# Optimization experiments

Hardware: AMD Instinct MI355X
Metric: run time of the kernel (lower is better)

## Reference

```python
"""One inference step of a hybrid decoder layer stack (DEPTH layers) serving a prompt group and a sample group with the same weights.

Each layer:
  mod = SiLU(c) @ w_ada + b_ada -> shift1, scale1, gate1, shift2, scale2, gate2 (per sequence)
  u = RMSNorm(x) * (1 + scale1) + shift1
  one combined input projection u @ w_in, columns partitioned into:
    short-conv branch A: B_a, C_a, h_a (each D_CONV_A)
    Mamba-2 branch B: z (D_INNER), xBC (D_XBC), dt (N_HEADS)
    branch gates: g_a, g_b (each D_MODEL)
  A: y_a = (B_a * conv3(C_a * h_a)) @ w_a_out                       (depthwise causal width-3 conv)
  B: xBC -> causal depthwise conv4 + SiLU -> x, B, C; chunked SSD scan (per-token exact);
     y = (ssd + D*x) * SiLU(z) -> group RMSNorm -> @ w_b_out
  x = x + gate1 * ((sigmoid(g_a) * y_a + sigmoid(g_b) * y_b) @ w_o)
  x = x + gate2 * (relu(RMSNorm(x) * (1 + scale2) + shift2) @ w_mlp1)^2 @ w_mlp2
Final RMSNorm.

Inputs:
  x_prompt (BATCH, SEQ, D_MODEL), x_sample (DEC_BATCH, DEC_SEQ, D_MODEL)
  c_prompt (BATCH, D_MODEL), c_sample (DEC_BATCH, D_MODEL)
  state_shortconv (DEPTH, DEC_BATCH, K_A-1, D_CONV_A)   last 2 conv-input rows of branch A
  state_ssm_conv  (DEPTH, DEC_BATCH, K_B-1, D_XBC)      last 3 pre-conv xBC rows of branch B
  state_ssm       (DEPTH, DEC_BATCH, N_HEADS, HEAD_DIM, D_STATE)  SSD recurrent state
  weights with a leading DEPTH axis, norm_f_g (D_MODEL,)
Output tuple:
  (y_prompt (BATCH, SEQ, D_MODEL), y_sample (DEC_BATCH, DEC_SEQ, D_MODEL),
   new_shortconv_prompt (DEPTH, BATCH, K_A-1, D_CONV_A), new_ssm_conv_prompt (DEPTH, BATCH, K_B-1, D_XBC),
   new_ssm_prompt (DEPTH, BATCH, N_HEADS, HEAD_DIM, D_STATE),
   new_shortconv_sample (DEPTH, DEC_BATCH, K_A-1, D_CONV_A), new_ssm_conv_sample (DEPTH, DEC_BATCH, K_B-1, D_XBC),
   new_ssm_sample (DEPTH, DEC_BATCH, N_HEADS, HEAD_DIM, D_STATE))
"""
import math
import jax, jax.numpy as jnp
from jax import lax
import numpy as np

D_MODEL = 1024
BATCH = 8
SEQ = 2048
DEPTH = 1
DEC_BATCH = 128
DEC_SEQ = 1

D_CONV_A = D_MODEL
K_A = 3
EXPAND = 2
D_INNER = EXPAND * D_MODEL
HEAD_DIM = 64
N_HEADS = D_INNER // HEAD_DIM
N_GROUPS = 4
HEADS_PER_GROUP = N_HEADS // N_GROUPS
D_STATE = 128
K_B = 4
CHUNK = 128
D_XBC = D_INNER + 2 * N_GROUPS * D_STATE
D_FF = 4 * D_MODEL
EPS = 1e-6

_SECTION_WIDTHS = [D_CONV_A, D_CONV_A, D_CONV_A, D_INNER, D_XBC, N_HEADS, D_MODEL, D_MODEL]
SPLIT_POINTS = [int(v) for v in np.cumsum(_SECTION_WIDTHS)[:-1]]
D_IN_PROJ = int(sum(_SECTION_WIDTHS))


def rmsnorm(x, g):
    xf = x.astype(jnp.float32)
    ms = jnp.mean(xf * xf, axis=-1, keepdims=True)
    return (xf * lax.rsqrt(ms + EPS) * g.astype(jnp.float32)).astype(x.dtype)


def group_rmsnorm(y, g):
    b, L, d = y.shape
    yf = y.astype(jnp.float32).reshape(b, L, N_GROUPS, d // N_GROUPS)
    ms = jnp.mean(yf * yf, axis=-1, keepdims=True)
    yn = (yf * lax.rsqrt(ms + EPS)).reshape(b, L, d)
    return (yn * g.astype(jnp.float32)).astype(y.dtype)


def causal_conv(u, prev, w, bias=None):
    K = w.shape[0]
    L = u.shape[1]
    full = jnp.concatenate([prev.astype(u.dtype), u], axis=1)
    out = full[:, 0:L] * w[0]
    for k in range(1, K):
        out = out + full[:, k:k + L] * w[k]
    if bias is not None:
        out = out + bias
    return out, full[:, L:]


def ssd(xh, dt, a, bm, cm, h0):
    b, L = xh.shape[0], xh.shape[1]
    q = min(CHUNK, L)
    nc = -(-L // q)
    pad = nc * q - L
    f32 = jnp.float32
    if pad:
        padt = lambda t: jnp.pad(t, [(0, 0), (0, pad)] + [(0, 0)] * (t.ndim - 2))
        xh, dt, bm, cm = padt(xh), padt(dt), padt(bm), padt(cm)
    G, R, P, N = N_GROUPS, HEADS_PER_GROUP, HEAD_DIM, D_STATE
    x = xh.reshape(b, nc, q, G, R, P).astype(f32)
    dtc = dt.reshape(b, nc, q, G, R)
    B = bm.reshape(b, nc, q, G, N).astype(f32)
    C = cm.reshape(b, nc, q, G, N).astype(f32)
    acs = jnp.cumsum(dtc * a.reshape(G, R), axis=2)
    acs_t = jnp.moveaxis(acs, 2, -1)
    seg = acs_t[..., :, None] - acs_t[..., None, :]
    causal = jnp.tril(jnp.ones((q, q), dtype=bool))
    lmat = jnp.exp(jnp.where(causal, seg, -jnp.inf))
    cb = jnp.einsum('bcqgn,bcsgn->bcgqs', C, B)
    wts = cb[:, :, :, None] * lmat * jnp.moveaxis(dtc, 2, -1)[..., None, :]
    y_diag = jnp.einsum('bcgrqs,bcsgrp->bcqgrp', wts, x)
    decay_end = jnp.exp(acs[:, :, -1:] - acs) * dtc
    states = jnp.einsum('bcsgn,bcsgr,bcsgrp->bcgrpn', B, decay_end, x)
    chunk_decay = jnp.exp(acs[:, :, -1])

    def step(h, inp):
        dec, st = inp
        return dec[..., None, None] * h + st, h

    h_last, h_in = lax.scan(step, h0.reshape(b, G, R, P, N).astype(f32),
                            (jnp.moveaxis(chunk_decay, 1, 0), jnp.moveaxis(states, 1, 0)))
    y_off = jnp.einsum('bcqgn,bcqgr,cbgrpn->bcqgrp', C, jnp.exp(acs), h_in)
    y = (y_diag + y_off).reshape(b, nc * q, N_HEADS, P)[:, :L]
    return y, h_last.reshape(b, N_HEADS, P, N)


def layer(x, c, st_a, st_bconv, st_ssm, w_ada, b_ada, norm1_g, w_in, conv_a_w, w_a_out,
          conv_b_w, conv_b_b, dt_bias, a_log, d_skip, ssm_norm_g, w_b_out, w_o,
          norm2_g, w_mlp1, w_mlp2):
    b_, L = x.shape[0], x.shape[1]
    mod = jax.nn.silu(c) @ w_ada + b_ada
    sh1, sc1, g1, sh2, sc2, g2 = jnp.split(mod[:, None, :], 6, axis=-1)
    u = rmsnorm(x, norm1_g) * (1 + sc1) + sh1
    proj = u @ w_in
    bgate, cgate, hval, z, xbc, dt_raw, ga, gb = jnp.split(proj, SPLIT_POINTS, axis=-1)
    conv_out, new_a = causal_conv(cgate * hval, st_a, conv_a_w)
    y_a = (bgate * conv_out) @ w_a_out
    xbc_c, new_bconv = causal_conv(xbc, st_bconv, conv_b_w, conv_b_b)
    xbc_c = jax.nn.silu(xbc_c)
    xs, bm, cm = jnp.split(xbc_c, [D_INNER, D_INNER + N_GROUPS * D_STATE], axis=-1)
    dt = jax.nn.softplus(dt_raw.astype(jnp.float32) + dt_bias.astype(jnp.float32))
    a = -jnp.exp(a_log.astype(jnp.float32))
    xh = xs.reshape(b_, L, N_HEADS, HEAD_DIM)
    y_s, new_ssm = ssd(xh, dt, a, bm.reshape(b_, L, N_GROUPS, D_STATE),
                       cm.reshape(b_, L, N_GROUPS, D_STATE), st_ssm)
    y_s = y_s + d_skip.astype(jnp.float32)[:, None] * xh.astype(jnp.float32)
    y_s = y_s.reshape(b_, L, D_INNER).astype(x.dtype) * jax.nn.silu(z)
    y_b = group_rmsnorm(y_s, ssm_norm_g) @ w_b_out
    merged = jax.nn.sigmoid(ga) * y_a + jax.nn.sigmoid(gb) * y_b
    x = x + g1 * (merged @ w_o)
    u2 = rmsnorm(x, norm2_g) * (1 + sc2) + sh2
    hmid = jnp.square(jax.nn.relu(u2 @ w_mlp1))
    x = x + g2 * (hmid @ w_mlp2)
    return x, new_a.astype(st_a.dtype), new_bconv.astype(st_bconv.dtype), new_ssm.astype(st_ssm.dtype)


def setup_inputs(seed: int = 0) -> dict:
    key = jax.random.key(seed)
    ks = jax.random.split(key, 32)
    f32 = jnp.float32

    def nrm(k, shape, scale):
        return jax.random.normal(k, shape, f32) * scale

    Ld = DEPTH
    dt0 = jnp.exp(jax.random.uniform(ks[10], (Ld, N_HEADS), f32, math.log(1e-3), math.log(1e-1)))
    return {
        'x_prompt': nrm(ks[0], (BATCH, SEQ, D_MODEL), 1.0),
        'x_sample': nrm(ks[1], (DEC_BATCH, DEC_SEQ, D_MODEL), 1.0),
        'c_prompt': nrm(ks[2], (BATCH, D_MODEL), 1.0),
        'c_sample': nrm(ks[3], (DEC_BATCH, D_MODEL), 1.0),
        'state_shortconv': nrm(ks[4], (Ld, DEC_BATCH, K_A - 1, D_CONV_A), 1.0),
        'state_ssm_conv': nrm(ks[5], (Ld, DEC_BATCH, K_B - 1, D_XBC), 1.0),
        'state_ssm': nrm(ks[6], (Ld, DEC_BATCH, N_HEADS, HEAD_DIM, D_STATE), 0.5),
        'w_ada': nrm(ks[7], (Ld, D_MODEL, 6 * D_MODEL), 0.5 * D_MODEL ** -0.5),
        'b_ada': nrm(ks[8], (Ld, 6 * D_MODEL), 0.02),
        'norm1_g': 1.0 + nrm(ks[9], (Ld, D_MODEL), 0.05),
        'w_in': nrm(ks[11], (Ld, D_MODEL, D_IN_PROJ), D_MODEL ** -0.5),
        'conv_a_w': nrm(ks[12], (Ld, K_A, D_CONV_A), K_A ** -0.5),
        'w_a_out': nrm(ks[13], (Ld, D_CONV_A, D_MODEL), D_CONV_A ** -0.5),
        'conv_b_w': nrm(ks[14], (Ld, K_B, D_XBC), K_B ** -0.5),
        'conv_b_b': nrm(ks[15], (Ld, D_XBC), 0.02),
        'dt_bias': dt0 + jnp.log(-jnp.expm1(-dt0)),
        'a_log': jnp.log(jax.random.uniform(ks[16], (Ld, N_HEADS), f32, 1.0, 16.0)),
        'd_skip': 1.0 + nrm(ks[17], (Ld, N_HEADS), 0.1),
        'ssm_norm_g': 1.0 + nrm(ks[18], (Ld, D_INNER), 0.05),
        'w_b_out': nrm(ks[19], (Ld, D_INNER, D_MODEL), D_INNER ** -0.5),
        'w_o': nrm(ks[20], (Ld, D_MODEL, D_MODEL), D_MODEL ** -0.5),
        'norm2_g': 1.0 + nrm(ks[21], (Ld, D_MODEL), 0.05),
        'w_mlp1': nrm(ks[22], (Ld, D_MODEL, D_FF), D_MODEL ** -0.5),
        'w_mlp2': nrm(ks[23], (Ld, D_FF, D_MODEL), D_FF ** -0.5),
        'norm_f_g': 1.0 + nrm(ks[24], (D_MODEL,), 0.05),
    }


def reference(x_prompt, x_sample, c_prompt, c_sample, state_shortconv, state_ssm_conv, state_ssm,
              w_ada, b_ada, norm1_g, w_in, conv_a_w, w_a_out, conv_b_w, conv_b_b, dt_bias, a_log,
              d_skip, ssm_norm_g, w_b_out, w_o, norm2_g, w_mlp1, w_mlp2, norm_f_g):
    yp, ys = x_prompt, x_sample
    bp = x_prompt.shape[0]
    pa, pbc, ps, sa, sbc, ss = [], [], [], [], [], []
    for l in range(DEPTH):
        lw = (w_ada[l], b_ada[l], norm1_g[l], w_in[l], conv_a_w[l], w_a_out[l], conv_b_w[l],
              conv_b_b[l], dt_bias[l], a_log[l], d_skip[l], ssm_norm_g[l], w_b_out[l], w_o[l],
              norm2_g[l], w_mlp1[l], w_mlp2[l])
        z_a = jnp.zeros((bp, K_A - 1, D_CONV_A), state_shortconv.dtype)
        z_bc = jnp.zeros((bp, K_B - 1, D_XBC), state_ssm_conv.dtype)
        z_s = jnp.zeros((bp, N_HEADS, HEAD_DIM, D_STATE), state_ssm.dtype)
        yp, na, nbc, ns = layer(yp, c_prompt, z_a, z_bc, z_s, *lw)
        pa.append(na); pbc.append(nbc); ps.append(ns)
        ys, na, nbc, ns = layer(ys, c_sample, state_shortconv[l], state_ssm_conv[l], state_ssm[l], *lw)
        sa.append(na); sbc.append(nbc); ss.append(ns)
    y_prompt = rmsnorm(yp, norm_f_g)
    y_sample = rmsnorm(ys, norm_f_g)
    return (y_prompt, y_sample, jnp.stack(pa), jnp.stack(pbc), jnp.stack(ps),
            jnp.stack(sa), jnp.stack(sbc), jnp.stack(ss))
```

## Files before the change

kernel.hip:

```cpp
#include <hip/hip_runtime.h>
#include <hip/hip_cooperative_groups.h>
#include <cstdio>
#include <cstdint>
namespace cg = cooperative_groups;
#define PROBE_EW 0
#define PROBE_CONV 0
#define PROBE_SSD 0
#define PROBE_SYNC 0
#define GSYNC() do { xcd_barrier(xb); if (PROBE_SYNC) xcd_barrier(xb); } while (0)

#define LAS __attribute__((address_space(3)))
typedef unsigned short bf16_t;
typedef short bf16x8 __attribute__((ext_vector_type(8)));
typedef short bf16x4 __attribute__((ext_vector_type(4)));
typedef float f32x4 __attribute__((ext_vector_type(4)));
typedef float f32x2 __attribute__((ext_vector_type(2)));
typedef unsigned u32x4 __attribute__((ext_vector_type(4)));
typedef unsigned u32x2 __attribute__((ext_vector_type(2)));

constexpr int D = 1024, NBP = 8, SEQ = 2048, MP = NBP * SEQ, NBS = 128, MTOT = MP + NBS, MPAD = 16640;
constexpr int DINP = 10496, DINNER = 2048, DXBC = 3072, NH = 32, HD = 64, DS = 128, DFF = 4096, DIN = 10272;
constexpr float EPS = 1e-6f;
constexpr size_t O_YP = 0, O_YS = 16777216, O_SCP = 16908288, O_SBP = 16924672, O_SSP = 16998400, O_SCS = 19095552, O_SBS = 19357696, O_SSS = 20537344;
constexpr size_t S1 = (size_t)MPAD * 1024 * 2;
constexpr size_t OFF_WADA = 0, OFF_WIN = 12582912, OFF_WAOUT = 34078720, OFF_WBOUT = 36175872, OFF_WO = 40370176, OFF_W1 = 42467328, OFF_W2 = 50855936,
                 OFF_CA = 59244544, OFF_MOD = 59768832, OFF_DTRAW = 66060288, OFF_DTP = 68190208, OFF_ACS = 70320128, OFF_SSQ = 72450048, OFF_U = 74579968,
                 OFF_R1 = OFF_U + S1, OFF_BG = OFF_R1, OFF_CI = OFF_R1 + S1, OFF_Z = OFF_R1 + 2 * S1, OFF_XBC = OFF_R1 + 4 * S1, OFF_GA = OFF_R1 + 7 * S1, OFF_GB = OFF_R1 + 8 * S1,
                 OFF_R2 = OFF_R1 + 9 * S1, OFF_BAR = OFF_R2 + 3 * S1, WS_END = OFF_BAR + 16384;
constexpr size_t OFF_VA = OFF_U, OFF_YA = OFF_BG, OFF_MERGED = OFF_CI, OFF_YG = OFF_XBC, OFF_HMID = OFF_R1, OFF_XBCC = OFF_R2, OFF_X1 = OFF_R2;

struct Params {
    const float* in[25];
    float* out;
    unsigned char* ws;
};
enum { I_XP = 0, I_XS, I_CP, I_CS, I_STA, I_STB, I_STS, I_WADA, I_BADA, I_N1G, I_WIN, I_CAW, I_WAOUT, I_CBW, I_CBB, I_DTB, I_ALOG, I_DSKIP, I_SNG, I_WBOUT, I_WO, I_N2G, I_W1, I_W2, I_NFG };

__device__ __forceinline__ unsigned cvt_pk_bf16(float lo, float hi) { unsigned r; asm volatile("v_cvt_pk_bf16_f32 %0, %1, %2" : "=v"(r) : "v"(lo), "v"(hi)); return r; }
__device__ __forceinline__ bf16_t f2bf(float f) { unsigned u = __float_as_uint(f); u += 0x7FFFu + ((u >> 16) & 1u); return (bf16_t)(u >> 16); }
__device__ __forceinline__ float bf2f(bf16_t b) { return __uint_as_float(((unsigned)b) << 16); }
__device__ __forceinline__ float bflo(unsigned u) { return __uint_as_float(u << 16); }
__device__ __forceinline__ float bfhi(unsigned u) { return __uint_as_float(u & 0xffff0000u); }
__device__ __forceinline__ float sigmoidf_(float x) { return __builtin_amdgcn_rcpf(1.f + __expf(-x)); }
__device__ __forceinline__ float siluf_(float x) { return x * sigmoidf_(x); }
__device__ __forceinline__ f32x4 cv4(const u32x2 u) { return (f32x4){bflo(u.x), bfhi(u.x), bflo(u.y), bfhi(u.y)}; }
__device__ __forceinline__ int fresh_tid() { int t = threadIdx.x; asm volatile("" : "+v"(t)); __builtin_assume(t >= 0 && t < 512); return t; }
__device__ __forceinline__ float wave_sum(float v) {
#pragma unroll
    for (int o = 1; o < 64; o <<= 1) v += __shfl_xor(v, o);
    return v;
}


#define XB_TMO      128
#define XB_XCNT(j)  (256  + 64 * (j))
#define XB_XSUB(j)  (1280 + 64 * (j))
#define XB_XGEN(j)  (2304 + 64 * (j))
#define XB_TOP      3328
#define XB_TOPGEN   3392
#define XCD_BAR_WORDS 3456
#define XB_SPIN_CAP (1u << 18)
// ... 147 lines not shown
            PG8_LDB(B1, 0, 1); PG8_STAGE(PG8_SB(0, 0), b2, voffB);
            PG8_BAR; PG8_WAIT_L(0); PG8_MMA(0, 1, At, B1); PG8_BAR;
            PG8_LDA(At, 0, 1); PG8_STAGE(PG8_SA(0, 0), a2, voffA);
            PG8_BAR; PG8_WAIT_L(0); PG8_MMA(1, 0, At, B0); PG8_BAR; PG8_SCHED;
            PG8_STAGE(PG8_SB(0, 1), b2 + hstep, voffB);
            PG8_WAIT_V(6); PG8_BAR; PG8_MMA(1, 1, At, B1); PG8_BAR;
            PG8_LDB(B0, 1, 0); PG8_SCHED; PG8_LDA(At, 1, 0); PG8_STAGE(PG8_SA(0, 1), a2 + hstep, voffA);
            PG8_WAIT_L(8); PG8_BAR; PG8_WAIT_L(0); PG8_MMA(0, 0, At, B0); PG8_BAR; PG8_SCHED;
            PG8_LDB(B1, 1, 1); PG8_STAGE(PG8_SB(1, 0), b3, voffB);
            PG8_BAR; PG8_WAIT_L(0); PG8_MMA(0, 1, At, B1); PG8_BAR;
            PG8_LDA(At, 1, 1); PG8_STAGE(PG8_SA(1, 0), a3, voffA);
            PG8_BAR; PG8_WAIT_L(0); PG8_MMA(1, 0, At, B0); PG8_BAR; PG8_SCHED;
            PG8_STAGE(PG8_SB(1, 1), b3 + hstep, voffB);
            PG8_WAIT_V(6); PG8_BAR; PG8_MMA(1, 1, At, B1); PG8_BAR;
            }
        }
        if constexpr (ALIGN_EPI) { if (wr == 0) PG8_BAR; }
        E(acc, cur, wr, wc, fr, fq);
        if (!has_next) break;
#pragma unroll
        for (int a = 0; a < 2; ++a)
#pragma unroll
            for (int b = 0; b < 2; ++b)
#pragma unroll
                for (int m = 0; m < 4; ++m)
#pragma unroll
                    for (int n = 0; n < 2; ++n) acc[a][b][m][n] = (f32x4){0.f, 0.f, 0.f, 0.f};
        cur = nxt; cA = nA; cB = nB; ++ui;
        if constexpr (ALIGN_EPI) { if (wr == 1) PG8_BAR; }
    }
    PG8_WAIT_V(0);
    if constexpr (!ALIGN_EPI) { if (wr == 0) PG8_BAR; }
    PG8_BAR;
#undef PG8_SA
#undef PG8_SB
#undef PG8_STAGE
#undef PG8_LDA
#undef PG8_LDB
#undef PG8_MMA
#undef PG8_WAIT_V
#undef PG8_WAIT_L
#undef PG8_BAR
#undef PG8_SCHED
}
}
using pg8::Unit;
typedef f32x4 AccT[2][2][4][2];

struct EpiF32Bias {
    static constexpr bool PERM = false;
    float* C; int ldc; const float* bias;
    __device__ __forceinline__ void operator()(const AccT& acc, const Unit& u, int wr, int wc, int fr, int fq) const {
        const int row0 = u.pm * 256 + wr * 64 + fr, col0 = u.pn * 256 + wc * 32 + 4 * fq;
#pragma unroll
        for (int ai = 0; ai < 2; ++ai)
#pragma unroll
            for (int m = 0; m < 4; ++m) { float* rowp = C + (size_t)(row0 + ai * 128 + m * 16) * ldc + col0;
#pragma unroll
                for (int bj = 0; bj < 2; ++bj)
#pragma unroll
                    for (int n = 0; n < 2; ++n) *(f32x4*)(rowp + bj * 128 + n * 16) = acc[ai][bj][m][n] + *(const f32x4*)(bias + col0 + bj * 128 + n * 16); }
    }
};
__device__ __forceinline__ u32x4 pack8(f32x4 v0, f32x4 v1) { u32x4 w; w.x = cvt_pk_bf16(v0[0], v0[1]); w.y = cvt_pk_bf16(v0[2], v0[3]); w.z = cvt_pk_bf16(v1[0], v1[1]); w.w = cvt_pk_bf16(v1[2], v1[3]); return w; }
struct EpiIn {
    static constexpr bool PERM = true;
    bf16_t *BG, *CI, *Z, *XBC, *GA, *GB; float* DT;
    __device__ __forceinline__ void operator()(const AccT& acc, const Unit& u, int wr, int wc, int fr, int fq) const {
        const int pn = u.pn, row0 = u.pm * 256 + wr * 64 + fr, cin = wc * 32 + 8 * fq;
        if (pn >= 4 && pn < 12) {
            const int col = (pn - 4) * 128 + cin;
#pragma unroll
            for (int ai = 0; ai < 2; ++ai)
#pragma unroll
                for (int m = 0; m < 4; ++m) { const size_t row = row0 + ai * 128 + m * 16;
                    *(u32x4*)(CI + row * 1024 + col) = pack8(acc[ai][0][m][0] * acc[ai][1][m][0], acc[ai][0][m][1] * acc[ai][1][m][1]); }
        } else if (pn == 40) {
            if (wc == 0) {
#pragma unroll
                for (int ai = 0; ai < 2; ++ai)
#pragma unroll
                    for (int m = 0; m < 4; ++m) { const size_t row = row0 + ai * 128 + m * 16;
                        *(f32x4*)(DT + row * 32 + 8 * fq) = acc[ai][0][m][0]; *(f32x4*)(DT + row * 32 + 8 * fq + 4) = acc[ai][0][m][1]; }
            }
        } else {
            bf16_t* O; int ldc, colt;
            if (pn < 4) { O = BG; ldc = 1024; colt = pn * 256; }
            else if (pn < 20) { O = Z; ldc = 2048; colt = (pn - 12) * 256; }
            else if (pn < 32) { O = XBC; ldc = 3072; colt = (pn - 20) * 256; }
            else if (pn < 36) { O = GA; ldc = 1024; colt = (pn - 32) * 256; }
            else { O = GB; ldc = 1024; colt = (pn - 36) * 256; }
#pragma unroll
            for (int ai = 0; ai < 2; ++ai)
#pragma unroll
                for (int m = 0; m < 4; ++m) { bf16_t* rowp = O + (size_t)(row0 + ai * 128 + m * 16) * ldc + colt + cin;
#pragma unroll
                    for (int bj = 0; bj < 2; ++bj) *(u32x4*)(rowp + bj * 128) = pack8(acc[ai][bj][m][0], acc[ai][bj][m][1]); }
        }
    }
};
template <int MODE> struct EpiGate {
    static constexpr bool PERM = true;
    bf16_t* O; const bf16_t* G; const bf16_t* Y; int ldc;
    __device__ __forceinline__ void operator()(const AccT& acc, const Unit& u, int wr, int wc, int fr, int fq) const {
        const int row0 = u.pm * 256 + wr * 64 + fr, col0 = u.pn * 256 + wc * 32 + 8 * fq;
#pragma unroll
        for (int ai = 0; ai < 2; ++ai)
#pragma unroll
            for (int m = 0; m < 4; ++m) { const size_t off = (size_t)(row0 + ai * 128 + m * 16) * ldc + col0;
#pragma unroll
                for (int bj = 0; bj < 2; ++bj) { f32x4 v0 = acc[ai][bj][m][0], v1 = acc[ai][bj][m][1];
                    if (MODE == 2) {
#pragma unroll
                        for (int j = 0; j < 4; ++j) { float a = fmaxf(v0[j], 0.f), b = fmaxf(v1[j], 0.f); v0[j] = a * a; v1[j] = b * b; }
                    } else {
                        const u32x4 gv = *(const u32x4*)(G + off + bj * 128);
                        v0[0] *= sigmoidf_(bflo(gv.x)); v0[1] *= sigmoidf_(bfhi(gv.x)); v0[2] *= sigmoidf_(bflo(gv.y)); v0[3] *= sigmoidf_(bfhi(gv.y));
                        v1[0] *= sigmoidf_(bflo(gv.z)); v1[1] *= sigmoidf_(bfhi(gv.z)); v1[2] *= sigmoidf_(bflo(gv.w)); v1[3] *= sigmoidf_(bfhi(gv.w));
                        if (MODE == 1) { const u32x4 yv = *(const u32x4*)(Y + off + bj * 128);
                            v0[0] += bflo(yv.x); v0[1] += bfhi(yv.x); v0[2] += bflo(yv.y); v0[3] += bfhi(yv.y);
                            v1[0] += bflo(yv.z); v1[1] += bfhi(yv.z); v1[2] += bflo(yv.w); v1[3] += bfhi(yv.w); }
                    }
                    *(u32x4*)(O + off + bj * 128) = pack8(v0, v1); } }
    }
};
struct EpiRes {
    static constexpr bool PERM = false;
    float* X1; const float* xp; const float* xs; const float* gate;
    __device__ __forceinline__ void operator()(const AccT& acc, const Unit& u, int wr, int wc, int fr, int fq) const {
        const int row0 = u.pm * 256 + wr * 64 + fr, col0 = u.pn * 256 + wc * 32 + 4 * fq;
#pragma unroll
        for (int ai = 0; ai < 2; ++ai)
#pragma unroll
            for (int m = 0; m < 4; ++m) { const int row = row0 + ai * 128 + m * 16;
                if (row < MTOT) {
                    const int seq = row < MP ? (row >> 11) : (NBP + row - MP);
                    const float* src = xp ? (row < MP ? xp + (size_t)row * D : xs + (size_t)(row - MP) * D) : X1 + (size_t)row * D;
                    const float* gr = gate + (size_t)seq * 6144;
#pragma unroll
                    for (int bj = 0; bj < 2; ++bj)
#pragma unroll
                        for (int n = 0; n < 2; ++n) { const int c = col0 + bj * 128 + n * 16;
                            *(f32x4*)(X1 + (size_t)row * D + c) = *(const f32x4*)(src + c) + *(const f32x4*)(gr + c) * acc[ai][bj][m][n]; }
                } }
    }
};


template <int KS, class Epi>
__device__ __forceinline__ void skinny_gemm(LAS unsigned char* lds, const bf16_t* A, const bf16_t* Bt, int N, int K, const Epi& E) {
    constexpr int RT = 8 / KS;
    const int tid = fresh_tid(), lane = tid & 63, w = __builtin_amdgcn_readfirstlane(tid >> 6), fr = lane & 15, fq = lane >> 4;
    const int nitems = (N / 16) * KS, klen = K / KS;
    LAS f32x4* red = (LAS f32x4*)lds;
    for (int it = blockIdx.x; it < nitems; it += gridDim.x) {
        const int ct = it / KS, rg = it % KS, rt = rg * RT + (w % RT), kq = w / RT;
        const bf16_t* ap = A + (size_t)(16 * rt + fr) * K + kq * klen + fq * 8;
        const bf16_t* bp = Bt + (size_t)(16 * ct + fr) * K + kq * klen + fq * 8;
        f32x4 acc0 = (f32x4){0.f, 0.f, 0.f, 0.f}, acc1 = acc0;
        for (int k = 0; k < klen; k += 256) {
            bf16x8 a[8], b[8];
#pragma unroll
            for (int j = 0; j < 8; ++j) { a[j] = *(const bf16x8*)(ap + k + 32 * j); b[j] = *(const bf16x8*)(bp + k + 32 * j); }
#pragma unroll
            for (int j = 0; j < 8; j += 2) { acc0 = __builtin_amdgcn_mfma_f32_16x16x32_bf16(b[j], a[j], acc0, 0, 0, 0); acc1 = __builtin_amdgcn_mfma_f32_16x16x32_bf16(b[j + 1], a[j + 1], acc1, 0, 0, 0); }
        }
        f32x4 acc = acc0 + acc1;
        if (KS > 1) {
            if (kq > 0) red[w * 64 + lane] = acc;
            __syncthreads();
            if (kq == 0) {
#pragma unroll
                for (int q = 1; q < KS; ++q) acc = acc + red[(w + q * RT) * 64 + lane];
                E(16 * rt + fr, 16 * ct + 4 * fq, acc);
            }
            __syncthreads();
        } else E(16 * rt + fr, 16 * ct + 4 * fq, acc);
    }
}
__device__ __forceinline__ u32x2 pack4(const f32x4 v) { u32x2 o; o.x = cvt_pk_bf16(v[0], v[1]); o.y = cvt_pk_bf16(v[2], v[3]); return o; }
template <int MODE> struct SkGate {
    bf16_t* O; const bf16_t* G; const bf16_t* Y; int ldc;
    __device__ __forceinline__ void operator()(int r, int c, f32x4 v) const {
        const size_t off = (size_t)(MP + r) * ldc + c;
        if (MODE == 2) {
#pragma unroll
            for (int j = 0; j < 4; ++j) { const float a = fmaxf(v[j], 0.f); v[j] = a * a; }
        } else {
            const f32x4 g = cv4(*(const u32x2*)(G + off));
#pragma unroll
            for (int j = 0; j < 4; ++j) v[j] *= sigmoidf_(g[j]);
            if (MODE == 1) v = v + cv4(*(const u32x2*)(Y + off));
        }
        *(u32x2*)(O + off) = pack4(v);
    }
};
struct SkRes {
    float* X1; const float* xs; const float* gate;
    __device__ __forceinline__ void operator()(int r, int c, f32x4 v) const {
        float* o = X1 + (size_t)(MP + r) * D + c;
        const f32x4 src = xs ? *(const f32x4*)(xs + (size_t)r * D + c) : *(const f32x4*)o;
        *(f32x4*)o = src + *(const f32x4*)(gate + (size_t)(NBP + r) * 6144 + c) * v;
    }
};

__device__ __forceinline__ int win_dest(int n) {
    if (n < 1024) return n;
    if (n < 2048) { const int j = n - 1024; return 1024 + (j >> 7) * 256 + (j & 127); }
    if (n < 3072) { const int j = n - 2048; return 1024 + (j >> 7) * 256 + 128 + (j & 127); }
    if (n < 8192) return n;
    if (n < 8224) return 10240 + (n - 8192);
    return n - 32;
}
__device__ __forceinline__ void transpose_tile(const float* W, int K, int N, bf16_t* WT, int kt, int ntile, bool remap, const float* kscale, LAS float* scr) {
    const int tid = threadIdx.x, k0 = kt * 64, n0 = ntile * 64, nl = tid & 63, ks = tid >> 6, n = n0 + nl;
#pragma unroll
    for (int i = 0; i < 8; ++i) { const int k = ks + 8 * i; float v = (n < N) ? W[(size_t)(k0 + k) * N + n] : 0.f; if (kscale) v *= kscale[k0 + k]; scr[nl * 65 + k] = v; }
    __syncthreads();
    const int nr = tid >> 3, kc = (tid & 7) * 8, ns = n0 + nr;
    if (ns < N) {
        const int dr = remap ? win_dest(ns) : ns;
        const LAS float* s = scr + nr * 65 + kc;
        u32x4 o; o.x = cvt_pk_bf16(s[0], s[1]); o.y = cvt_pk_bf16(s[2], s[3]); o.z = cvt_pk_bf16(s[4], s[5]); o.w = cvt_pk_bf16(s[6], s[7]);
        *(u32x4*)(WT + (size_t)dr * K + k0 + kc) = o;
    }
    __syncthreads();
}
__device__ __forceinline__ void phase0(const Params& p, LAS unsigned char* lds, int part) {
    LAS float* scr = (LAS float*)lds;
    unsigned char* ws = p.ws;
    constexpr int T_ADA = 16 * 96, T_IN = 16 * 161, T_AO = 16 * 16, T_BO = 32 * 16, T_O = 16 * 16, T_1 = 16 * 64, T_2 = 64 * 16;
    constexpr int TOT = T_ADA + T_IN + T_AO + T_BO + T_O + T_1 + T_2;
    constexpr int NMOD = 24;
    if (part == 0) {
        for (int it = blockIdx.x; it < T_ADA; it += gridDim.x) transpose_tile(p.in[I_WADA], 1024, 6144, (bf16_t*)(ws + OFF_WADA), it / 96, it % 96, false, nullptr, scr);
        bf16_t* cA = (bf16_t*)(ws + OFF_CA);
        for (int i = blockIdx.x * 512 + threadIdx.x; i < (NBP + NBS) * D; i += gridDim.x * 512) {
            const int row = i >> 10, k = i & 1023;
            const float v = row < NBP ? p.in[I_CP][row * D + k] : p.in[I_CS][(row - NBP) * D + k];
            cA[i] = f2bf(siluf_(v));
        }
        return;
    }
    for (int it = T_ADA + (int)blockIdx.x - NMOD; it < TOT; it += (int)gridDim.x - NMOD) {
        int r = it - T_ADA;
        if (r < T_IN) { transpose_tile(p.in[I_WIN], 1024, DIN, (bf16_t*)(ws + OFF_WIN), r / 161, r % 161, true, nullptr, scr); continue; } r -= T_IN;
        if (r < T_AO) { transpose_tile(p.in[I_WAOUT], 1024, 1024, (bf16_t*)(ws + OFF_WAOUT), r / 16, r % 16, false, nullptr, scr); continue; } r -= T_AO;
        if (r < T_BO) { transpose_tile(p.in[I_WBOUT], 2048, 1024, (bf16_t*)(ws + OFF_WBOUT), r / 16, r % 16, false, p.in[I_SNG], scr); continue; } r -= T_BO;
        if (r < T_O) { transpose_tile(p.in[I_WO], 1024, 1024, (bf16_t*)(ws + OFF_WO), r / 16, r % 16, false, nullptr, scr); continue; } r -= T_O;
        if (r < T_1) { transpose_tile(p.in[I_W1], 1024, 4096, (bf16_t*)(ws + OFF_W1), r / 64, r % 64, false, nullptr, scr); continue; } r -= T_1;
        transpose_tile(p.in[I_W2], 4096, 1024, (bf16_t*)(ws + OFF_W2), r / 16, r % 16, false, nullptr, scr);
    }
}

__device__ __forceinline__ void rownorm_mod(const float* xrow, const float* g, const float* sc, const float* sh, bf16_t* orow, int lane) {
    f32x4 v[4]; float s = 0.f;
#pragma unroll
    for (int j = 0; j < 4; ++j) { v[j] = ((const f32x4*)xrow)[lane + 64 * j]; s += (v[j][0] * v[j][0] + v[j][1] * v[j][1]) + (v[j][2] * v[j][2] + v[j][3] * v[j][3]); }
    const float rstd = rsqrtf(wave_sum(s) * (1.f / D) + EPS);
#pragma unroll
    for (int j = 0; j < 4; ++j) { const int i4 = lane + 64 * j;
        const f32x4 gg = ((const f32x4*)g)[i4], scv = ((const f32x4*)sc)[i4], shv = ((const f32x4*)sh)[i4];
        const f32x4 o = v[j] * rstd * gg * (scv + 1.f) + shv;
        u32x2 w; w.x = cvt_pk_bf16(o[0], o[1]); w.y = cvt_pk_bf16(o[2], o[3]);
        ((u32x2*)orow)[i4] = w; }
}
__device__ __forceinline__ void phase_rownorm(const Params& p, const float* xp, const float* xs, const float* gvec, int sc_off, int sh_off, bf16_t* U) {
    const int tid_ = fresh_tid(), lane = tid_ & 63, gw = blockIdx.x * 8 + (tid_ >> 6), NW = gridDim.x * 8;
    const float* mod = (const float*)(p.ws + OFF_MOD);
    for (int row = gw; row < MTOT; row += NW) {
        const int seq = row < MP ? (row >> 11) : (NBP + row - MP);
        const float* xrow = row < MP ? xp + (size_t)row * D : xs + (size_t)(row - MP) * D;
        rownorm_mod(xrow, gvec, mod + (size_t)seq * 6144 + sc_off, mod + (size_t)seq * 6144 + sh_off, U + (size_t)row * D, lane);
    }
}
__device__ __forceinline__ void phase_final(const Params& p) {
    const int tid_ = fresh_tid(), lane = tid_ & 63, gw = blockIdx.x * 8 + (tid_ >> 6), NW = gridDim.x * 8;
    const float* X = (const float*)(p.ws + OFF_X1); const float* g = p.in[I_NFG];
    for (int row = gw; row < MTOT; row += NW) {
        const float* xrow = X + (size_t)row * D;
        float* orow = row < MP ? p.out + O_YP + (size_t)row * D : p.out + O_YS + (size_t)(row - MP) * D;
        f32x4 v[4]; float s = 0.f;
#pragma unroll
        for (int j = 0; j < 4; ++j) { v[j] = ((const f32x4*)xrow)[lane + 64 * j]; s += (v[j][0] * v[j][0] + v[j][1] * v[j][1]) + (v[j][2] * v[j][2] + v[j][3] * v[j][3]); }
        const float rstd = rsqrtf(wave_sum(s) * (1.f / D) + EPS);
#pragma unroll
        for (int j = 0; j < 4; ++j) ((f32x4*)orow)[lane + 64 * j] = v[j] * rstd * ((const f32x4*)g)[lane + 64 * j];
    }
}

struct F8 { f32x4 a, b; };
__device__ __forceinline__ F8 ld8bf(const bf16_t* p) { const u32x4 u = *(const u32x4*)p; F8 r; r.a = (f32x4){bflo(u.x), bfhi(u.x), bflo(u.y), bfhi(u.y)}; r.b = (f32x4){bflo(u.z), bfhi(u.z), bflo(u.w), bfhi(u.w)}; return r; }
__device__ __forceinline__ F8 cv8(const u32x4 u) { F8 r; r.a = (f32x4){bflo(u.x), bfhi(u.x), bflo(u.y), bfhi(u.y)}; r.b = (f32x4){bflo(u.z), bfhi(u.z), bflo(u.w), bfhi(u.w)}; return r; }
__device__ __forceinline__ F8 ld8f(const float* p) { F8 r; r.a = *(const f32x4*)p; r.b = *(const f32x4*)(p + 4); return r; }
__device__ __forceinline__ void st8f(float* p, const F8& v) { *(f32x4*)p = v.a; *(f32x4*)(p + 4) = v.b; }
__device__ __forceinline__ F8 zero8() { F8 r; r.a = (f32x4){0.f, 0.f, 0.f, 0.f}; r.b = r.a; return r; }
__device__ __forceinline__ void phase_conv(const Params& p, LAS unsigned char* lds) {
    unsigned char* ws = p.ws;
    const bf16_t* BG = (const bf16_t*)(ws + OFF_BG); const bf16_t* CI = (const bf16_t*)(ws + OFF_CI); const bf16_t* XBC = (const bf16_t*)(ws + OFF_XBC);
// ... 255 lines not shown
                float y = (hn[0] * Cv[0] + hn[1] * Cv[1]) + (hn[2] * Cv[2] + hn[3] * Cv[3]);
#pragma unroll
                for (int o = 1; o < 32; o <<= 1) y += __shfl_xor(y, o);
                const float gt = (y + sD * sxv[i]) * siluf_(szv[i]);
                if (n4 == 0) YG[(size_t)sr * 2048 + sh * 64 + pp] = f2bf(gt);
                part += gt * gt; }
            if (n4 == 0) red[pr] = part;
            prev_sr = sr; prev_sh = sh;
        }
    }
#undef SSD_PREFETCH
    float* so = p.out + O_SSP + (((size_t)b * NH + h) * HD + 16 * hpt + fr) * DS;
#pragma unroll
    for (int i = 0; i < 4; ++i) *(f32x4*)(so + 16 * (hnb + i) + 4 * fq) = hacc[i];
    __syncthreads();
    if (tid == 0 && prev_sr >= 0) { float v = 0.f;
#pragma unroll
        for (int i = 0; i < 16; ++i) v += red[i];
        SSQ[(size_t)prev_sr * 32 + prev_sh] = v; }
    __syncthreads();
}
__device__ __forceinline__ void phase_ssd(const Params& p, LAS unsigned char* lds) {
    for (int u = blockIdx.x; u < NBP * NH; u += gridDim.x) {
        const int xcd = u & 7, j = u >> 3, pair = xcd * 4 + (j >> 3), hr = j & 7;
        ssd_unit(p, lds, pair >> 2, (pair & 3) * 8 + hr, u);
    }
}
__device__ __forceinline__ void phase_gnorm(const Params& p) {
    bf16_t* YG = (bf16_t*)(p.ws + OFF_YG); const float* SSQ = (const float*)(p.ws + OFF_SSQ);
    for (int i = blockIdx.x * 512 + fresh_tid(); i < MTOT * 256; i += gridDim.x * 512) {
        const int row = i >> 8, cu = i & 255, g = cu >> 6;
        const f32x4 s0 = *(const f32x4*)(SSQ + (size_t)row * 32 + 8 * g), s1 = *(const f32x4*)(SSQ + (size_t)row * 32 + 8 * g + 4);
        const float rstd = rsqrtf(((s0[0] + s0[1]) + (s0[2] + s0[3]) + (s1[0] + s1[1]) + (s1[2] + s1[3])) * (1.f / 512.f) + EPS);
        bf16_t* q = YG + (size_t)row * 2048 + cu * 8;
        const F8 v = ld8bf(q);
        *(u32x4*)q = pack8(v.a * rstd, v.b * rstd);
    }
}

__global__ void __launch_bounds__(512, 2) fwd_megakernel(Params p) {
    extern __shared__ __attribute__((aligned(16))) unsigned char shm[];
    LAS unsigned char* lds = (LAS unsigned char*)shm;
    cg::grid_group grid = cg::this_grid();
    unsigned char* ws = p.ws;
    const int G = gridDim.x, cid = blockIdx.x;
    float* mod = (float*)(ws + OFF_MOD);
    pg8::StaticOrder S;
    volatile LAS unsigned* xst = (volatile LAS unsigned*)(lds + 131072);
    if (threadIdx.x == 0) { xst[0] = 0u; xst[1] = 0u; }
    __syncthreads();
    XcdBarrier xb = xcd_barrier_post((unsigned*)(ws + OFF_BAR), xst);

    phase0(p, lds, 0);
    grid.sync();
    if (cid < 24) {
        pg8::Gemm g{(const bf16_t*)(ws + OFF_CA), (const bf16_t*)(ws + OFF_WADA), 256, 6144, 1024};
        EpiF32Bias E{mod, 6144, p.in[I_BADA]};
        S.init(g.M, g.N, 24, cid); pg8::gemm_phase<EpiF32Bias, pg8::StaticOrder, true, true>(lds, g, S, E);
    } else phase0(p, lds, 1);
    GSYNC();
    phase_rownorm(p, p.in[I_XP], p.in[I_XS], p.in[I_N1G], 1024, 0, (bf16_t*)(ws + OFF_U));
    if (PROBE_EW) phase_rownorm(p, p.in[I_XP], p.in[I_XS], p.in[I_N1G], 1024, 0, (bf16_t*)(ws + OFF_U));
    GSYNC();
    {
        pg8::Gemm g{(const bf16_t*)(ws + OFF_U), (const bf16_t*)(ws + OFF_WIN), MPAD, DINP, 1024};
        EpiIn E{(bf16_t*)(ws + OFF_BG), (bf16_t*)(ws + OFF_CI), (bf16_t*)(ws + OFF_Z), (bf16_t*)(ws + OFF_XBC), (bf16_t*)(ws + OFF_GA), (bf16_t*)(ws + OFF_GB), (float*)(ws + OFF_DTRAW)};
        S.init(g.M, g.N, G, cid); pg8::gemm_phase<EpiIn, pg8::StaticOrder, true, true>(lds, g, S, E);
    }
    GSYNC();
    phase_conv(p, lds);
    if (PROBE_CONV) { __syncthreads(); phase_conv(p, lds); }
    GSYNC();
    phase_ssd(p, lds);
    if (PROBE_SSD) { __syncthreads(); phase_ssd(p, lds); }
    GSYNC();
    phase_gnorm(p);
    GSYNC();
    {
        pg8::Gemm ga{(const bf16_t*)(ws + OFF_VA), (const bf16_t*)(ws + OFF_WAOUT), MP, 1024, 1024};
        EpiGate<0> Ea{(bf16_t*)(ws + OFF_YA), (const bf16_t*)(ws + OFF_GA), nullptr, 1024};
        S.init(ga.M, ga.N, G, cid); pg8::gemm_phase<EpiGate<0>, pg8::StaticOrder, true, true>(lds, ga, S, Ea);
        __syncthreads();
        pg8::Gemm gb{(const bf16_t*)(ws + OFF_YG), (const bf16_t*)(ws + OFF_WBOUT), MP, 1024, 2048};
        EpiGate<1> Eb{(bf16_t*)(ws + OFF_MERGED), (const bf16_t*)(ws + OFF_GB), (const bf16_t*)(ws + OFF_YA), 1024};
        pg8::gemm_phase<EpiGate<1>, pg8::StaticOrder, true, true>(lds, gb, S, Eb);
        __syncthreads();
        SkGate<0> Sa{(bf16_t*)(ws + OFF_YA), (const bf16_t*)(ws + OFF_GA), nullptr, 1024};
        skinny_gemm<4>(lds, (const bf16_t*)(ws + OFF_VA) + (size_t)MP * 1024, (const bf16_t*)(ws + OFF_WAOUT), 1024, 1024, Sa);
        SkGate<1> Sb{(bf16_t*)(ws + OFF_MERGED), (const bf16_t*)(ws + OFF_GB), (const bf16_t*)(ws + OFF_YA), 1024};
        skinny_gemm<4>(lds, (const bf16_t*)(ws + OFF_YG) + (size_t)MP * 2048, (const bf16_t*)(ws + OFF_WBOUT), 1024, 2048, Sb);
    }
    GSYNC();
    {
        pg8::Gemm g{(const bf16_t*)(ws + OFF_MERGED), (const bf16_t*)(ws + OFF_WO), MP, 1024, 1024};
        EpiRes E{(float*)(ws + OFF_X1), p.in[I_XP], p.in[I_XS], mod + 2048};
        S.init(g.M, g.N, G, cid); pg8::gemm_phase<EpiRes, pg8::StaticOrder, true, true>(lds, g, S, E);
        __syncthreads();
        SkRes Sk{(float*)(ws + OFF_X1), p.in[I_XS], mod + 2048};
        skinny_gemm<4>(lds, (const bf16_t*)(ws + OFF_MERGED) + (size_t)MP * 1024, (const bf16_t*)(ws + OFF_WO), 1024, 1024, Sk);
    }
    GSYNC();
    {
        const float* X1 = (const float*)(ws + OFF_X1);
        phase_rownorm(p, X1, X1 + (size_t)MP * D, p.in[I_N2G], 4096, 3072, (bf16_t*)(ws + OFF_U));
        if (PROBE_EW) phase_rownorm(p, X1, X1 + (size_t)MP * D, p.in[I_N2G], 4096, 3072, (bf16_t*)(ws + OFF_U));
    }
    GSYNC();
    {
        pg8::Gemm g{(const bf16_t*)(ws + OFF_U), (const bf16_t*)(ws + OFF_W1), MP, DFF, 1024};
        EpiGate<2> E{(bf16_t*)(ws + OFF_HMID), nullptr, nullptr, DFF};
        S.init(g.M, g.N, G, cid); pg8::gemm_phase<EpiGate<2>, pg8::StaticOrder, true, true>(lds, g, S, E);
        __syncthreads();
        SkGate<2> Sk{(bf16_t*)(ws + OFF_HMID), nullptr, nullptr, DFF};
        skinny_gemm<1>(lds, (const bf16_t*)(ws + OFF_U) + (size_t)MP * 1024, (const bf16_t*)(ws + OFF_W1), DFF, 1024, Sk);
    }
    GSYNC();
    {
        pg8::Gemm g{(const bf16_t*)(ws + OFF_HMID), (const bf16_t*)(ws + OFF_W2), MP, 1024, DFF};
        EpiRes E{(float*)(ws + OFF_X1), nullptr, nullptr, mod + 5120};
        S.init(g.M, g.N, G, cid); pg8::gemm_phase<EpiRes, pg8::StaticOrder, true, true>(lds, g, S, E);
        __syncthreads();
        SkRes Sk{(float*)(ws + OFF_X1), nullptr, mod + 5120};
        skinny_gemm<4>(lds, (const bf16_t*)(ws + OFF_HMID) + (size_t)MP * DFF, (const bf16_t*)(ws + OFF_W2), 1024, DFF, Sk);
    }
    GSYNC();
    phase_final(p);
    if (PROBE_EW) phase_final(p);
}

extern "C" void kernel_launch(void* const* d_in, const int* in_sizes, int n_in, void* d_out, int out_size, void* d_ws, size_t ws_size, hipStream_t stream) {
    constexpr int LDS_BYTES = 131072 + 16;
    static int grid = 0;
    if (grid == 0) {
        if (n_in != 25 || ws_size < WS_END) { fprintf(stderr, "kernel_launch: unexpected n_in %d / ws %zu (need %zu)\n", n_in, ws_size, (size_t)WS_END); grid = -1; return; }
        int dev = 0, cus = 0, per_cu = 0;
        (void)hipGetDevice(&dev);
        (void)hipDeviceGetAttribute(&cus, hipDeviceAttributeMultiprocessorCount, dev);
        if (hipFuncSetAttribute((const void*)fwd_megakernel, hipFuncAttributeMaxDynamicSharedMemorySize, LDS_BYTES) != hipSuccess) { fprintf(stderr, "kernel_launch: hipFuncSetAttribute failed\n"); grid = -1; return; }
        if (hipOccupancyMaxActiveBlocksPerMultiprocessor(&per_cu, (const void*)fwd_megakernel, 512, LDS_BYTES) != hipSuccess || per_cu < 1) { fprintf(stderr, "kernel_launch: occupancy query says %d blocks per CU\n", per_cu); grid = -1; return; }
        grid = cus;
    }
    if (grid < 0) return;
    Params p{};
    for (int i = 0; i < 25; ++i) p.in[i] = (const float*)d_in[i];
    p.out = (float*)d_out; p.ws = (unsigned char*)d_ws;
    (void)hipMemsetAsync((unsigned char*)d_ws + OFF_BAR, 0, 16384, stream);
    void* args[] = {&p};
    hipError_t e = hipLaunchCooperativeKernel((const void*)fwd_megakernel, dim3(grid), dim3(512), args, LDS_BYTES, stream);
    if (e != hipSuccess) fprintf(stderr, "cooperative launch failed: %s (grid %d)\n", hipGetErrorString(e), grid);
}
```

Before: 1.226 ms.

## Defer output-weight transposes past in-proj GEMM and batch epilogue loads

Splits the weight-transpose prologue so only the in-projection weights are transposed before the main in-proj GEMM. The remaining output and MLP weight transposes now run after the in-proj GEMM, on blocks that finish early, which overlaps them with the tail of that phase. The grid.sync after phase0 is replaced by the lighter XCD barrier. The gate, residual and bias epilogues hoist per-column loads and issue all row loads before any stores, to expose memory-level parallelism. This adds register pressure in the epilogues. It also relies on the residual epilogue assuming every row is valid and that the gate row is pm>>3, which drops the row < MTOT guard and the separate handling of sample rows.

```diff
diff --git a/kernel.hip b/kernel.hip
--- a/kernel.hip
+++ b/kernel.hip
@@ -7,6 +7,8 @@
 #define PROBE_CONV 0
 #define PROBE_SSD 0
 #define PROBE_SYNC 0
+#define PROBE_INPROJ 0
+#define PROBE_MLP1 0
 #define GSYNC() do { xcd_barrier(xb); if (PROBE_SYNC) xcd_barrier(xb); } while (0)
 
 #define LAS __attribute__((address_space(3)))
@@ -260,6 +262,11 @@
     float* C; int ldc; const float* bias;
     __device__ __forceinline__ void operator()(const AccT& acc, const Unit& u, int wr, int wc, int fr, int fq) const {
         const int row0 = u.pm * 256 + wr * 64 + fr, col0 = u.pn * 256 + wc * 32 + 4 * fq;
+        f32x4 bv[2][2];
+#pragma unroll
+        for (int bj = 0; bj < 2; ++bj)
+#pragma unroll
+            for (int n = 0; n < 2; ++n) bv[bj][n] = *(const f32x4*)(bias + col0 + bj * 128 + n * 16);
 #pragma unroll
         for (int ai = 0; ai < 2; ++ai)
 #pragma unroll
@@ -267,7 +274,7 @@
 #pragma unroll
                 for (int bj = 0; bj < 2; ++bj)
 #pragma unroll
-                    for (int n = 0; n < 2; ++n) *(f32x4*)(rowp + bj * 128 + n * 16) = acc[ai][bj][m][n] + *(const f32x4*)(bias + col0 + bj * 128 + n * 16); }
+                    for (int n = 0; n < 2; ++n) *(f32x4*)(rowp + bj * 128 + n * 16) = acc[ai][bj][m][n] + bv[bj][n]; }
     }
 };
 __device__ __forceinline__ u32x4 pack8(f32x4 v0, f32x4 v1) { u32x4 w; w.x = cvt_pk_bf16(v0[0], v0[1]); w.y = cvt_pk_bf16(v0[2], v0[3]); w.z = cvt_pk_bf16(v1[0], v1[1]); w.w = cvt_pk_bf16(v1[2], v1[3]); return w; }
@@ -313,23 +320,33 @@
     __device__ __forceinline__ void operator()(const AccT& acc, const Unit& u, int wr, int wc, int fr, int fq) const {
         const int row0 = u.pm * 256 + wr * 64 + fr, col0 = u.pn * 256 + wc * 32 + 8 * fq;
 #pragma unroll
-        for (int ai = 0; ai < 2; ++ai)
-#pragma unroll
-            for (int m = 0; m < 4; ++m) { const size_t off = (size_t)(row0 + ai * 128 + m * 16) * ldc + col0;
-#pragma unroll
-                for (int bj = 0; bj < 2; ++bj) { f32x4 v0 = acc[ai][bj][m][0], v1 = acc[ai][bj][m][1];
+        for (int ai = 0; ai < 2; ++ai) {
+            u32x4 gv[4][2], yv[4][2];
+            if (MODE != 2) {
+#pragma unroll
+                for (int m = 0; m < 4; ++m)
+#pragma unroll
+                    for (int bj = 0; bj < 2; ++bj) { const size_t off = (size_t)(row0 + ai * 128 + m * 16) * ldc + col0 + bj * 128;
+                        gv[m][bj] = *(const u32x4*)(G + off); if (MODE == 1) yv[m][bj] = *(const u32x4*)(Y + off); }
+            }
+#pragma unroll
+            for (int m = 0; m < 4; ++m)
+#pragma unroll
+                for (int bj = 0; bj < 2; ++bj) { const size_t off = (size_t)(row0 + ai * 128 + m * 16) * ldc + col0 + bj * 128;
+                    f32x4 v0 = acc[ai][bj][m][0], v1 = acc[ai][bj][m][1];
                     if (MODE == 2) {
 #pragma unroll
                         for (int j = 0; j < 4; ++j) { float a = fmaxf(v0[j], 0.f), b = fmaxf(v1[j], 0.f); v0[j] = a * a; v1[j] = b * b; }
                     } else {
-                        const u32x4 gv = *(const u32x4*)(G + off + bj * 128);
-                        v0[0] *= sigmoidf_(bflo(gv.x)); v0[1] *= sigmoidf_(bfhi(gv.x)); v0[2] *= sigmoidf_(bflo(gv.y)); v0[3] *= sigmoidf_(bfhi(gv.y));
-                        v1[0] *= sigmoidf_(bflo(gv.z)); v1[1] *= sigmoidf_(bfhi(gv.z)); v1[2] *= sigmoidf_(bflo(gv.w)); v1[3] *= sigmoidf_(bfhi(gv.w));
-                        if (MODE == 1) { const u32x4 yv = *(const u32x4*)(Y + off + bj * 128);
-                            v0[0] += bflo(yv.x); v0[1] += bfhi(yv.x); v0[2] += bflo(yv.y); v0[3] += bfhi(yv.y);
-                            v1[0] += bflo(yv.z); v1[1] += bfhi(yv.z); v1[2] += bflo(yv.w); v1[3] += bfhi(yv.w); }
+                        const u32x4 g = gv[m][bj];
+                        v0[0] *= sigmoidf_(bflo(g.x)); v0[1] *= sigmoidf_(bfhi(g.x)); v0[2] *= sigmoidf_(bflo(g.y)); v0[3] *= sigmoidf_(bfhi(g.y));
+                        v1[0] *= sigmoidf_(bflo(g.z)); v1[1] *= sigmoidf_(bfhi(g.z)); v1[2] *= sigmoidf_(bflo(g.w)); v1[3] *= sigmoidf_(bfhi(g.w));
+                        if (MODE == 1) { const u32x4 y = yv[m][bj];
+                            v0[0] += bflo(y.x); v0[1] += bfhi(y.x); v0[2] += bflo(y.y); v0[3] += bfhi(y.y);
+                            v1[0] += bflo(y.z); v1[1] += bfhi(y.z); v1[2] += bflo(y.w); v1[3] += bfhi(y.w); }
                     }
-                    *(u32x4*)(O + off + bj * 128) = pack8(v0, v1); } }
+                    *(u32x4*)(O + off) = pack8(v0, v1); }
+        }
     }
 };
 struct EpiRes {
@@ -337,23 +354,31 @@
     float* X1; const float* xp; const float* xs; const float* gate;
     __device__ __forceinline__ void operator()(const AccT& acc, const Unit& u, int wr, int wc, int fr, int fq) const {
         const int row0 = u.pm * 256 + wr * 64 + fr, col0 = u.pn * 256 + wc * 32 + 4 * fq;
-#pragma unroll
-        for (int ai = 0; ai < 2; ++ai)
-#pragma unroll
-            for (int m = 0; m < 4; ++m) { const int row = row0 + ai * 128 + m * 16;
-                if (row < MTOT) {
-                    const int seq = row < MP ? (row >> 11) : (NBP + row - MP);
-                    const float* src = xp ? (row < MP ? xp + (size_t)row * D : xs + (size_t)(row - MP) * D) : X1 + (size_t)row * D;
-                    const float* gr = gate + (size_t)seq * 6144;
-#pragma unroll
-                    for (int bj = 0; bj < 2; ++bj)
-#pragma unroll
-                        for (int n = 0; n < 2; ++n) { const int c = col0 + bj * 128 + n * 16;
-                            *(f32x4*)(X1 + (size_t)row * D + c) = *(const f32x4*)(src + c) + *(const f32x4*)(gr + c) * acc[ai][bj][m][n]; }
-                } }
+        const float* src = xp ? xp : X1;
+        const float* gr = gate + (size_t)(u.pm >> 3) * 6144 + col0;
+        f32x4 gv[2][2];
+#pragma unroll
+        for (int bj = 0; bj < 2; ++bj)
+#pragma unroll
+            for (int n = 0; n < 2; ++n) gv[bj][n] = *(const f32x4*)(gr + bj * 128 + n * 16);
+#pragma unroll
+        for (int ai = 0; ai < 2; ++ai) {
+            f32x4 xv[4][2][2];
+#pragma unroll
+            for (int m = 0; m < 4; ++m)
+#pragma unroll
+                for (int bj = 0; bj < 2; ++bj)
+#pragma unroll
+                    for (int n = 0; n < 2; ++n) xv[m][bj][n] = *(const f32x4*)(src + (size_t)(row0 + ai * 128 + m * 16) * D + col0 + bj * 128 + n * 16);
+#pragma unroll
+            for (int m = 0; m < 4; ++m)
+#pragma unroll
+                for (int bj = 0; bj < 2; ++bj)
+#pragma unroll
+                    for (int n = 0; n < 2; ++n) *(f32x4*)(X1 + (size_t)(row0 + ai * 128 + m * 16) * D + col0 + bj * 128 + n * 16) = xv[m][bj][n] + gv[bj][n] * acc[ai][bj][m][n];
+        }
     }
 };
-
 
 template <int KS, class Epi>
 __device__ __forceinline__ void skinny_gemm(LAS unsigned char* lds, const bf16_t* A, const bf16_t* Bt, int N, int K, const Epi& E) {
@@ -450,9 +475,15 @@
         }
         return;
     }
-    for (int it = T_ADA + (int)blockIdx.x - NMOD; it < TOT; it += (int)gridDim.x - NMOD) {
-        int r = it - T_ADA;
-        if (r < T_IN) { transpose_tile(p.in[I_WIN], 1024, DIN, (bf16_t*)(ws + OFF_WIN), r / 161, r % 161, true, nullptr, scr); continue; } r -= T_IN;
+    if (part == 1) {
+        for (int r = (int)blockIdx.x - NMOD; r < T_IN; r += (int)gridDim.x - NMOD) transpose_tile(p.in[I_WIN], 1024, DIN, (bf16_t*)(ws + OFF_WIN), r / 161, r % 161, true, nullptr, scr);
+        return;
+    }
+    constexpr int FIRST2 = (65 * 41) % 256;
+    const int nw2 = (int)gridDim.x > FIRST2 ? (int)gridDim.x - FIRST2 : (int)gridDim.x, w2 = (int)gridDim.x > FIRST2 ? (int)blockIdx.x - FIRST2 : (int)blockIdx.x;
+    if (w2 < 0) return;
+    for (int it = w2; it < T_AO + T_BO + T_O + T_1 + T_2; it += nw2) {
+        int r = it;
         if (r < T_AO) { transpose_tile(p.in[I_WAOUT], 1024, 1024, (bf16_t*)(ws + OFF_WAOUT), r / 16, r % 16, false, nullptr, scr); continue; } r -= T_AO;
         if (r < T_BO) { transpose_tile(p.in[I_WBOUT], 2048, 1024, (bf16_t*)(ws + OFF_WBOUT), r / 16, r % 16, false, p.in[I_SNG], scr); continue; } r -= T_BO;
         if (r < T_O) { transpose_tile(p.in[I_WO], 1024, 1024, (bf16_t*)(ws + OFF_WO), r / 16, r % 16, false, nullptr, scr); continue; } r -= T_O;
@@ -814,7 +845,8 @@
     XcdBarrier xb = xcd_barrier_post((unsigned*)(ws + OFF_BAR), xst);
 
     phase0(p, lds, 0);
-    grid.sync();
+    if (p.ws == nullptr) grid.sync();
+    GSYNC();
     if (cid < 24) {
         pg8::Gemm g{(const bf16_t*)(ws + OFF_CA), (const bf16_t*)(ws + OFF_WADA), 256, 6144, 1024};
         EpiF32Bias E{mod, 6144, p.in[I_BADA]};
@@ -828,6 +860,9 @@
         pg8::Gemm g{(const bf16_t*)(ws + OFF_U), (const bf16_t*)(ws + OFF_WIN), MPAD, DINP, 1024};
         EpiIn E{(bf16_t*)(ws + OFF_BG), (bf16_t*)(ws + OFF_CI), (bf16_t*)(ws + OFF_Z), (bf16_t*)(ws + OFF_XBC), (bf16_t*)(ws + OFF_GA), (bf16_t*)(ws + OFF_GB), (float*)(ws + OFF_DTRAW)};
         S.init(g.M, g.N, G, cid); pg8::gemm_phase<EpiIn, pg8::StaticOrder, true, true>(lds, g, S, E);
+        if (PROBE_INPROJ) { __syncthreads(); pg8::gemm_phase<EpiIn, pg8::StaticOrder, true, true>(lds, g, S, E); }
+        __syncthreads();
+        phase0(p, lds, 2);
     }
     GSYNC();
     phase_conv(p, lds);
@@ -872,6 +907,7 @@
         pg8::Gemm g{(const bf16_t*)(ws + OFF_U), (const bf16_t*)(ws + OFF_W1), MP, DFF, 1024};
         EpiGate<2> E{(bf16_t*)(ws + OFF_HMID), nullptr, nullptr, DFF};
         S.init(g.M, g.N, G, cid); pg8::gemm_phase<EpiGate<2>, pg8::StaticOrder, true, true>(lds, g, S, E);
+        if (PROBE_MLP1) { __syncthreads(); pg8::gemm_phase<EpiGate<2>, pg8::StaticOrder, true, true>(lds, g, S, E); }
         __syncthreads();
         SkGate<2> Sk{(bf16_t*)(ws + OFF_HMID), nullptr, nullptr, DFF};
         skinny_gemm<1>(lds, (const bf16_t*)(ws + OFF_U) + (size_t)MP * 1024, (const bf16_t*)(ws + OFF_W1), DFF, 1024, Sk);
```

Result: no change. 1.204 ms (-1.8%).
